# Kernel tuning notes

Measured on AMD Instinct MI355X. Metric: run time of the kernel, lower is better.

Reference implementation:

```python
"""Hybrid decoder trunk (DEPTH layers), parallel gated branches, Griffin-style merge.

Inputs:
  x: (BATCH, SEQ, D_MODEL) residual stream
  p: (DEPTH, BATCH, SEQ, PLE_DIM) per-layer input embeddings
  parameters stacked over a leading DEPTH axis (rpe_table and final_norm_g shared).
Each layer: h = RMSNorm(x); one combined input projection of h whose columns are
partitioned among (A) MoBA block-sparse attention q/k/v + SiLU gate path,
(B) sliding-window GQA with sinks q/k/v + SiLU gate path, (C) conv + RG-LRU
input + SiLU gate path, and 3 per-channel sigmoid merge gates. Each branch output
(BRANCH_WIDTH wide) is multiplied by SiLU(gate path), projected to D_MODEL,
weighted by its sigmoid merge gate, summed, passed through one output projection
and added to x. Then x += sigmoid(RMSNorm(x) W_pg) * (p[i] W_pp).
A T5 relative-position bias table (32 buckets x all attention heads) is shared by
all layers and added to the logits of both attention branches.
Output: RMSNorm(x_final), shape (BATCH, SEQ, D_MODEL).
"""
import math
import jax, jax.numpy as jnp
from jax import lax
import numpy as np


D_MODEL = 2048
BATCH = 4
SEQ = 4096
DEPTH = 2

PLE_DIM = 256
N_BRANCH = 3
BRANCH_WIDTH = D_MODEL // 2
A_HEADS = 8
A_HEAD_DIM = BRANCH_WIDTH // A_HEADS
MOBA_BLOCK = 256
MOBA_TOPK = 3
MOBA_CHUNK = 32
B_Q_HEADS = 16
B_KV_HEADS = 4
B_HEAD_DIM = BRANCH_WIDTH // B_Q_HEADS
B_KV_WIDTH = B_KV_HEADS * B_HEAD_DIM
WINDOW = 128
C_BLOCKS = 8
C_BLOCK_DIM = BRANCH_WIDTH // C_BLOCKS
CONV_WIDTH = 4
LRU_C = 8.0
RPE_BUCKETS = 32
RPE_MAX_DIST = 128
RPE_HEADS = A_HEADS + B_Q_HEADS
EPS = 1e-6
NEG = -1e30
IN_SPLIT_SIZES = (BRANCH_WIDTH, BRANCH_WIDTH, BRANCH_WIDTH, BRANCH_WIDTH,
                  BRANCH_WIDTH, B_KV_WIDTH, B_KV_WIDTH, BRANCH_WIDTH,
                  BRANCH_WIDTH, BRANCH_WIDTH,
                  N_BRANCH * D_MODEL)
IN_WIDTH = sum(IN_SPLIT_SIZES)


def rmsnorm(x, g):
    xf = x.astype(jnp.float32)
    y = xf * lax.rsqrt(jnp.mean(xf * xf, axis=-1, keepdims=True) + EPS)
    return (y * g.astype(jnp.float32)).astype(x.dtype)


def t5_bucket(dist):
    n = jnp.maximum(dist, 0)
    max_exact = RPE_BUCKETS // 2
    large = max_exact + (jnp.log(jnp.maximum(n, 1).astype(jnp.float32) / max_exact)
                         / math.log(RPE_MAX_DIST / max_exact)
                         * (RPE_BUCKETS - max_exact)).astype(jnp.int32)
    large = jnp.minimum(large, RPE_BUCKETS - 1)
    return jnp.where(n < max_exact, n, large)


def moba_attention(q, k, v, table):
    bsz, seq, nh, dh = q.shape
    L = MOBA_BLOCK
    nb = -(-seq // L)
    pad = nb * L - seq
    scale = dh ** -0.5
    qh = q.transpose(0, 2, 1, 3)
    kb = jnp.pad(k, ((0, 0), (0, pad), (0, 0), (0, 0))).reshape(bsz, nb, L, nh, dh).transpose(0, 3, 1, 2, 4)
    vb = jnp.pad(v, ((0, 0), (0, pad), (0, 0), (0, 0))).reshape(bsz, nb, L, nh, dh).transpose(0, 3, 1, 2, 4)
    qblk = jnp.arange(seq) // L
    n_sel = min(MOBA_TOPK, nb - 1)
    if n_sel > 0:
        kmean = jnp.mean(kb.astype(jnp.float32), axis=3)
        gate = jnp.einsum('bhsd,bhnd->bhsn', qh.astype(jnp.float32), kmean)
        past = jnp.arange(nb)[None, :] < qblk[:, None]
        gate = jnp.where(past, gate, NEG)
        _, sel = lax.top_k(gate, n_sel)
    bi = jnp.arange(bsz)[:, None, None, None]
    hi = jnp.arange(nh)[None, :, None, None]

    def chunk(c):
        start = c * MOBA_CHUNK
        qc = lax.dynamic_slice_in_dim(qh, start, MOBA_CHUNK, axis=2)
        qpos = start + jnp.arange(MOBA_CHUNK)
        j = start // L
        k_own = lax.dynamic_index_in_dim(kb, j, axis=2, keepdims=False)
        v_own = lax.dynamic_index_in_dim(vb, j, axis=2, keepdims=False)
        dist = qpos[:, None] - (j * L + jnp.arange(L))[None, :]
        s_own = jnp.einsum('bhcd,bhld->bhcl', qc, k_own, preferred_element_type=jnp.float32) * scale
        s_own = s_own + table[:, t5_bucket(dist)].astype(jnp.float32)
        s_own = jnp.where(dist >= 0, s_own, NEG)
        if n_sel == 0:
            p_own = jax.nn.softmax(s_own, axis=-1).astype(v.dtype)
            return jnp.einsum('bhcl,bhld->bhcd', p_own, v_own)
        idx = lax.dynamic_slice_in_dim(sel, start, MOBA_CHUNK, axis=2)
        k_g = kb[bi, hi, idx]
        v_g = vb[bi, hi, idx]
        dist_g = qpos[None, None, :, None, None] - (idx[..., None] * L + jnp.arange(L))
        s_g = jnp.einsum('bhcd,bhcnld->bhcnl', qc, k_g, preferred_element_type=jnp.float32) * scale
        s_g = s_g + table[hi[..., None], t5_bucket(dist_g)].astype(jnp.float32)
        s_g = jnp.where((idx < j)[..., None], s_g, NEG)
        logits = jnp.concatenate([s_g.reshape(bsz, nh, MOBA_CHUNK, n_sel * L), s_own], axis=-1)
        p = jax.nn.softmax(logits, axis=-1).astype(v.dtype)
        p_g = p[..., :n_sel * L].reshape(bsz, nh, MOBA_CHUNK, n_sel, L)
        p_own = p[..., n_sel * L:]
        return (jnp.einsum('bhcnl,bhcnld->bhcd', p_g, v_g)
                + jnp.einsum('bhcl,bhld->bhcd', p_own, v_own))

    out = lax.map(chunk, jnp.arange(seq // MOBA_CHUNK))
    return out.transpose(1, 0, 3, 2, 4).reshape(bsz, seq, nh * dh)


def swa_attention(q, k, v, sinks, table):
    bsz, seq, hq, dh = q.shape
    hkv = k.shape[2]
    grp = hq // hkv
    W = WINDOW
    nb = seq // W
    scale = dh ** -0.5
    qb = q.reshape(bsz, nb, W, hkv, grp, dh)
    kb = k.reshape(bsz, nb, W, hkv, dh)
    vb = v.reshape(bsz, nb, W, hkv, dh)
    kband = jnp.concatenate([jnp.pad(kb, ((0, 0), (1, 0), (0, 0), (0, 0), (0, 0)))[:, :-1], kb], axis=2)
    vband = jnp.concatenate([jnp.pad(vb, ((0, 0), (1, 0), (0, 0), (0, 0), (0, 0)))[:, :-1], vb], axis=2)
    s = jnp.einsum('bnqhgd,bnlhd->bhgnql', qb, kband, preferred_element_type=jnp.float32) * scale
    koff = jnp.arange(2 * W) - W
    dist = jnp.arange(W)[:, None] - koff[None, :]
    bias = table[t5_bucket(dist)].transpose(2, 0, 1).reshape(hkv, grp, 1, W, 2 * W)
    s = s + bias.astype(jnp.float32)
    kpos = jnp.arange(nb)[:, None, None] * W + koff[None, None, :]
    mask = (dist >= 0)[None] & (dist < W)[None] & (kpos >= 0)
    s = jnp.where(mask, s, NEG)
    sink_col = jnp.broadcast_to(sinks.astype(jnp.float32).reshape(1, hkv, grp, 1, 1, 1), s.shape[:-1] + (1,))
    p = jax.nn.softmax(jnp.concatenate([s, sink_col], axis=-1), axis=-1)[..., :-1].astype(v.dtype)
    out = jnp.einsum('bhgnql,bnlhd->bnqhgd', p, vband)
    return out.reshape(bsz, seq, hq * dh)


def rglru_branch(xc, conv_w, conv_b, w_r, b_r, w_i, b_i, lam):
    bsz, seq, ch = xc.shape
    conv = lax.conv_general_dilated(xc, conv_w.reshape(CONV_WIDTH, 1, ch), window_strides=(1,),
                                    padding=[(CONV_WIDTH - 1, 0)], dimension_numbers=('NWC', 'WIO', 'NWC'),
                                    feature_group_count=ch) + conv_b
    xb = conv.reshape(bsz, seq, C_BLOCKS, C_BLOCK_DIM)
    r = jax.nn.sigmoid((jnp.einsum('bsnc,ncd->bsnd', xb, w_r).reshape(bsz, seq, ch) + b_r).astype(jnp.float32))
    i = jax.nn.sigmoid((jnp.einsum('bsnc,ncd->bsnd', xb, w_i).reshape(bsz, seq, ch) + b_i).astype(jnp.float32))
    log_a = -LRU_C * r * jax.nn.softplus(-lam.astype(jnp.float32))
    a = jnp.exp(log_a)
    b = jnp.sqrt(jnp.maximum(-jnp.expm1(2.0 * log_a), 0.0)) * (i * conv.astype(jnp.float32))

    def combine(left, right):
        a1, b1 = left
        a2, b2 = right
        return a1 * a2, a2 * b1 + b2

    _, h = lax.associative_scan(combine, (a, b), axis=1)
    return h.astype(xc.dtype)


def mixer_layer(x, p_i, rpe_table, norm_g, w_in, sinks, conv_w, conv_b, w_r, b_r, w_i, b_i, lam,
                w_br, w_out, ple_norm_g, w_pg, w_pp):
    bsz, seq, _ = x.shape
    h = rmsnorm(x, norm_g)
    proj = h @ w_in
    cuts = [int(c) for c in np.cumsum(IN_SPLIT_SIZES)[:-1]]
    qa, ka, va, ga, qb, kb, vb, gb, xc, gc, mg = jnp.split(proj, cuts, axis=-1)
    ya = moba_attention(qa.reshape(bsz, seq, A_HEADS, A_HEAD_DIM), ka.reshape(bsz, seq, A_HEADS, A_HEAD_DIM),
                        va.reshape(bsz, seq, A_HEADS, A_HEAD_DIM), rpe_table[:, :A_HEADS].T)
    yb = swa_attention(qb.reshape(bsz, seq, B_Q_HEADS, B_HEAD_DIM), kb.reshape(bsz, seq, B_KV_HEADS, B_HEAD_DIM),
                       vb.reshape(bsz, seq, B_KV_HEADS, B_HEAD_DIM), sinks, rpe_table[:, A_HEADS:])
    yc = rglru_branch(xc, conv_w, conv_b, w_r, b_r, w_i, b_i, lam)
    y = jnp.stack([ya * jax.nn.silu(ga), yb * jax.nn.silu(gb), yc * jax.nn.silu(gc)], axis=2)
    y_d = jnp.einsum('bsnc,ncd->bsnd', y, w_br)
    gates = jax.nn.sigmoid(mg.reshape(bsz, seq, N_BRANCH, D_MODEL))
    merged = jnp.einsum('bsnd,bsnd->bsd', gates, y_d)
    x = x + merged @ w_out
    x = x + jax.nn.sigmoid(rmsnorm(x, ple_norm_g) @ w_pg) * (p_i @ w_pp)
    return x


def setup_inputs(seed: int = 0) -> dict:
    key = jax.random.key(seed)
    ks = jax.random.split(key, 20)
    f32 = jnp.float32
    nrm = lambda k, shape, s: jax.random.normal(k, shape, f32) * s
    a8 = jax.random.uniform(ks[12], (DEPTH, BRANCH_WIDTH), f32, 0.9, 0.999)
    a = a8 ** (1.0 / LRU_C)
    lam = jnp.log(a) - jnp.log1p(-a)
    return {
        'x': nrm(ks[0], (BATCH, SEQ, D_MODEL), 1.0),
        'p': nrm(ks[1], (DEPTH, BATCH, SEQ, PLE_DIM), 1.0),
        'rpe_table': nrm(ks[2], (RPE_BUCKETS, RPE_HEADS), 0.1),
        'norm_g': 1.0 + nrm(ks[3], (DEPTH, D_MODEL), 0.02),
        'w_in': nrm(ks[4], (DEPTH, D_MODEL, IN_WIDTH), D_MODEL ** -0.5),
        'sinks': nrm(ks[5], (DEPTH, B_Q_HEADS), 0.5),
        'conv_w': nrm(ks[6], (DEPTH, CONV_WIDTH, BRANCH_WIDTH), CONV_WIDTH ** -0.5),
        'conv_b': nrm(ks[7], (DEPTH, BRANCH_WIDTH), 0.01),
        'w_r': nrm(ks[8], (DEPTH, C_BLOCKS, C_BLOCK_DIM, C_BLOCK_DIM), C_BLOCK_DIM ** -0.5),
        'b_r': nrm(ks[9], (DEPTH, BRANCH_WIDTH), 0.01),
        'w_i': nrm(ks[10], (DEPTH, C_BLOCKS, C_BLOCK_DIM, C_BLOCK_DIM), C_BLOCK_DIM ** -0.5),
        'b_i': nrm(ks[11], (DEPTH, BRANCH_WIDTH), 0.01),
        'lam': lam,
        'w_br': nrm(ks[13], (DEPTH, N_BRANCH, BRANCH_WIDTH, D_MODEL), BRANCH_WIDTH ** -0.5),
        'w_out': nrm(ks[14], (DEPTH, D_MODEL, D_MODEL), D_MODEL ** -0.5),
        'ple_norm_g': 1.0 + nrm(ks[15], (DEPTH, D_MODEL), 0.02),
        'w_pg': nrm(ks[16], (DEPTH, D_MODEL, D_MODEL), D_MODEL ** -0.5),
        'w_pp': nrm(ks[17], (DEPTH, PLE_DIM, D_MODEL), PLE_DIM ** -0.5),
        'final_norm_g': 1.0 + nrm(ks[18], (D_MODEL,), 0.02),
    }


def reference(x, p, rpe_table, norm_g, w_in, sinks, conv_w, conv_b, w_r, b_r, w_i, b_i, lam,
              w_br, w_out, ple_norm_g, w_pg, w_pp, final_norm_g):
    for i in range(DEPTH):
        x = mixer_layer(x, p[i], rpe_table, norm_g[i], w_in[i], sinks[i], conv_w[i], conv_b[i],
                        w_r[i], b_r[i], w_i[i], b_i[i], lam[i], w_br[i], w_out[i],
                        ple_norm_g[i], w_pg[i], w_pp[i])
    return rmsnorm(x, final_norm_g)
```

## Files before the change

### kernel.hip

```cpp
#include <hip/hip_runtime.h>
#include <hip/hip_cooperative_groups.h>
#include <cstdio>
#include <cstdint>
namespace cg = cooperative_groups;

#define LAS __attribute__((address_space(3)))
typedef unsigned short bf16_t;
typedef short bf16x8 __attribute__((ext_vector_type(8)));
typedef float f32x4 __attribute__((ext_vector_type(4)));
typedef float f32x2 __attribute__((ext_vector_type(2)));
typedef float f32x16 __attribute__((ext_vector_type(16)));
typedef unsigned u32x4 __attribute__((ext_vector_type(4)));
typedef unsigned u32x2 __attribute__((ext_vector_type(2)));
typedef __bf16 bf16x2_t __attribute__((ext_vector_type(2)));

constexpr int BATCH = 4, SEQ = 4096, DM = 2048, M = BATCH * SEQ, DEPTH = 2, PLE = 256;
constexpr int NIN = 14848, NA = 8704, NG = 6144;
constexpr int C_QA = 0, C_KA = 1024, C_VA = 2048, C_GA = 3072, C_QB = 4096, C_KB = 5120, C_VB = 5376, C_GB = 5632, C_XC = 6656, C_GC = 7680;
constexpr float EPS = 1e-6f, LOG2E = 1.4426950408889634f, NEGF = -1e30f;

constexpr size_t SZ_WIN = (size_t)DEPTH * NIN * DM * 2, SZ_WBR = (size_t)DEPTH * 3 * DM * 1024 * 2, SZ_WSQ = (size_t)DEPTH * DM * DM * 2;
constexpr size_t SZ_WPP = (size_t)DEPTH * DM * PLE * 2, SZ_WRI = (size_t)DEPTH * 8 * 128 * 128 * 2;
constexpr int N8 = 10752, NB16 = 4096;
constexpr size_t OFF_WIN = 0, OFF_WIN8 = OFF_WIN, OFF_WINB = OFF_WIN8 + (size_t)DEPTH * N8 * DM, OFF_XB8 = OFF_WINB + (size_t)DEPTH * NB16 * DM * 2, OFF_WBR = OFF_WIN + SZ_WIN, OFF_WOUT = OFF_WBR + SZ_WBR, OFF_WPG = OFF_WOUT + SZ_WSQ, OFF_WPP = OFF_WPG + SZ_WSQ;
// ... 522 lines not shown
    float ps_ = 0.f; \
    _Pragma("unroll") for (int r = 0; r < 16; ++r) { p0[r] = __builtin_amdgcn_exp2f(p0[r] - m); p1[r] = __builtin_amdgcn_exp2f(p1[r] - m); ps_ += p0[r] + p1[r]; } \
    l += ps_; \
    pw[0] = (u32x4){pk2(p0[0], p0[1]), pk2(p0[2], p0[3]), pk2(p0[4], p0[5]), pk2(p0[6], p0[7])}; \
    pw[1] = (u32x4){pk2(p0[8], p0[9]), pk2(p0[10], p0[11]), pk2(p0[12], p0[13]), pk2(p0[14], p0[15])}; \
    pw[2] = (u32x4){pk2(p1[0], p1[1]), pk2(p1[2], p1[3]), pk2(p1[4], p1[5]), pk2(p1[6], p1[7])}; \
    pw[3] = (u32x4){pk2(p1[8], p1[9]), pk2(p1[10], p1[11]), pk2(p1[12], p1[13]), pk2(p1[14], p1[15])}; } while (0)

__device__ __forceinline__ void moba_load_q(bf16x8 (&qr)[8], const Ptrs& P, size_t qrow, int h, int hi) {
#pragma unroll
    for (int ks = 0; ks < 8; ++ks) qr[ks] = *(const bf16x8*)(P.PA() + qrow * NA + C_QA + h * 128 + ks * 16 + hi * 8);
}
__device__ __forceinline__ void moba_list_item(const Ptrs& P, int bh, int j) {
    const int tid = opq((P.wave << 6) | lane_id()), lane = tid & 63, wid = __builtin_amdgcn_readfirstlane(tid >> 6), r32 = lane & 31, hi = lane >> 5;
    const int b = bh >> 3, h = bh & 7, t = j * 256 + 32 * wid + r32;
    bf16x8 qr[8]; moba_load_q(qr, P, (size_t)(b * SEQ + t), h, hi);
    f32x16 ga = {};
#pragma unroll
    for (int ks = 0; ks < 8; ++ks) { const bf16x8 kf = *(const bf16x8*)(P.KM() + ((size_t)(bh * 16 + (r32 & 15))) * 128 + ks * 16 + hi * 8);
        ga = __builtin_amdgcn_mfma_f32_32x32x16_bf16(kf, qr[ks], ga, 0, 0, 0); }
    float g[16];
#pragma unroll
    for (int e = 0; e < 8; ++e) { const float mine = ga[e], oth = __shfl_xor(mine, 32);
        const float lo = hi ? oth : mine, hh = hi ? mine : oth;
        g[(e & 3) + 8 * (e >> 2)] = lo; g[4 + (e & 3) + 8 * (e >> 2)] = hh; }
    const float NI = -3.0e38f;
    unsigned sel = 0u;
#pragma unroll
    for (int pass = 0; pass < 3; ++pass) { float best = NI; int bi = -1;
#pragma unroll
        for (int n = 0; n < 16; ++n) { const bool ok = (n < j) && (((sel >> n) & 1u) == 0u) && (g[n] > best); best = ok ? g[n] : best; bi = ok ? n : bi; }
        if (bi >= 0) sel |= 1u << bi; }
    for (int n = 0; n < j; ++n) {
        const bool sb = (((sel >> n) & 1u) != 0u) && (hi == 0);
        const unsigned long long mk = __ballot(sb);
        if (mk != 0ull) {
            unsigned base = 0u;
            if (lane == 0) base = atomicAdd(P.SELCNT() + bh * 16 + n, (unsigned)__popcll(mk));
            base = (unsigned)__builtin_amdgcn_readfirstlane((int)base);
            if (sb) { const unsigned pos = base + (unsigned)__popcll(mk & ((1ull << lane) - 1ull)); const unsigned k = (unsigned)__popc(sel & ((1u << n) - 1u));
                if (pos < 4096u) P.LIST()[(size_t)(bh * 16 + n) * 4096 + pos] = (unsigned)t | (k << 12); }
        }
    }
}
__device__ __forceinline__ void moba_kv_item(LAS unsigned char* lds, const Ptrs& P, int bh, int n, int part, bool split) {
    const int tid = opq((P.wave << 6) | lane_id()), lane = tid & 63, wid = __builtin_amdgcn_readfirstlane(tid >> 6), r32 = lane & 31, hi = lane >> 5;
    const int b = bh >> 3, h = bh & 7;
    const float SC = 0.08838834764831845f * LOG2E;
    LAS unsigned char* kb = lds; LAS unsigned char* vb = lds + 69632; LAS float* lut = (LAS float*)(lds + 136192);
    if (tid < 129) lut[tid] = P.rpe[t5_bucket(tid) * 24 + h] * LOG2E;
    const float cbias = P.rpe[31 * 24 + h] * LOG2E;
    {   const int kr = tid >> 4, kc8 = tid & 15, vd = tid >> 5, vk8 = tid & 31;
        u32x4 rg[8], rv[8];
#pragma unroll
        for (int i = 0; i < 8; ++i) rg[i] = *(const u32x4*)(P.PA() + (size_t)(b * SEQ + n * 256 + kr + 32 * i) * NA + C_KA + h * 128 + kc8 * 8);
#pragma unroll
        for (int i = 0; i < 8; ++i) rv[i] = *(const u32x4*)(P.VTA() + ((size_t)(bh * 128 + vd + 16 * i)) * SEQ + n * 256 + vk8 * 8);
#pragma unroll
        for (int i = 0; i < 8; ++i) *(LAS u32x4*)(kb + (kr + 32 * i) * 272 + kc8 * 16) = rg[i];
#pragma unroll
        for (int i = 0; i < 8; ++i) { *(LAS u32x2*)(vb + (vd + 16 * i) * 520 + vk8 * 16) = (u32x2){rv[i].x, rv[i].y}; *(LAS u32x2*)(vb + (vd + 16 * i) * 520 + vk8 * 16 + 8) = (u32x2){rv[i].z, rv[i].w}; }
    }
    int cnt = (int)P.SELCNT()[bh * 16 + n]; cnt = cnt < 4096 ? cnt : 4096; cnt = __builtin_amdgcn_readfirstlane(cnt);
    int beg = 0, end = cnt;
    if (split) { int half = ((cnt >> 1) + 31) & ~31; half = half < cnt ? half : cnt; if (part == 0) end = half; else beg = half; }
    __syncthreads();
    const int ntile = (end - beg + 31) >> 5;
    const unsigned* list = P.LIST() + (size_t)(bh * 16 + n) * 4096;
    bf16x8 qn[8]; unsigned en = 0u; bool vn = false;
    if (wid < ntile) { const int idx = beg + wid * 32 + r32; vn = idx < end; en = list[vn ? idx : beg]; moba_load_q(qn, P, (size_t)(b * SEQ + (int)(en & 4095u)), h, hi); }
#pragma unroll 1
    for (int qt = wid; qt < ntile; qt += 8) {
        const bool valid = vn; const unsigned e = en;
        const int t = (int)(e & 4095u), k = (int)(e >> 12);
        bf16x8 qr[8];
#pragma unroll
        for (int ks = 0; ks < 8; ++ks) qr[ks] = qn[ks];
        if (qt + 8 < ntile) { const int idx = beg + (qt + 8) * 32 + r32; vn = idx < end; en = list[vn ? idx : beg]; moba_load_q(qn, P, (size_t)(b * SEQ + (int)(en & 4095u)), h, hi); }
        float m = NEGF, l = 0.f; f32x16 o[4]; o[0] = f32x16{}; o[1] = f32x16{}; o[2] = f32x16{}; o[3] = f32x16{};
        const bool allfar = (__ballot(t < n * 256 + 383) == 0ull);
#pragma unroll 1
        for (int kvt = 0; kvt < 4; ++kvt) {
            f32x16 p0 = {}, p1 = {};
__builtin_amdgcn_s_setprio(1);
#pragma unroll
            for (int ks = 0; ks < 8; ++ks) { const bf16x8 k0 = *(const LAS bf16x8*)(kb + (kvt * 64 + r32) * 272 + ks * 32 + hi * 16), k1 = *(const LAS bf16x8*)(kb + (kvt * 64 + 32 + r32) * 272 + ks * 32 + hi * 16);
                p0 = __builtin_amdgcn_mfma_f32_32x32x16_bf16(k0, qr[ks], p0, 0, 0, 0); p1 = __builtin_amdgcn_mfma_f32_32x32x16_bf16(k1, qr[ks], p1, 0, 0, 0); }
__builtin_amdgcn_s_setprio(0);
            if (allfar) {
#pragma unroll
                for (int r = 0; r < 16; ++r) { p0[r] = p0[r] * SC + cbias; p1[r] = p1[r] * SC + cbias; }
            } else {
                const int dbase = t - n * 256 - 64 * kvt;
#pragma unroll
                for (int g4 = 0; g4 < 4; ++g4) {
#pragma unroll
                    for (int e4 = 0; e4 < 4; ++e4) { const int r = 4 * g4 + e4; const int d0 = dbase - crow(r, hi), d1 = d0 - 32;
                        p0[r] = p0[r] * SC + lut[min(max(d0, 0), 128)]; p1[r] = p1[r] * SC + lut[min(max(d1, 0), 128)]; }
                    __builtin_amdgcn_sched_barrier(0);
                }
            }
            u32x4 pw[4];
            SOFTMAX_TILE(p0, p1, m, l, 4, o, pw);
__builtin_amdgcn_s_setprio(1);
#pragma unroll
            for (int sl = 0; sl < 4; ++sl)
#pragma unroll
                for (int dt = 0; dt < 4; ++dt) { const LAS unsigned char* vp = vb + (dt * 32 + r32) * 520 + (kvt * 64 + 16 * sl + 4 * hi) * 2;
                    const u32x2 lo = *(const LAS u32x2*)vp, hh = *(const LAS u32x2*)(vp + 16);
                    const u32x4 vf = {lo.x, lo.y, hh.x, hh.y};
                    o[dt] = __builtin_amdgcn_mfma_f32_32x32x16_bf16(__builtin_bit_cast(bf16x8, vf), __builtin_bit_cast(bf16x8, pw[sl]), o[dt], 0, 0, 0); }
__builtin_amdgcn_s_setprio(0);
        }
        const float lt = l + __shfl_xor(l, 32); const float inv = __builtin_amdgcn_rcpf(lt);
        if (valid) {
            const size_t slot = ((size_t)bh * SEQ + t) * 3 + k;
            if (hi == 0) *(f32x2*)(P.ML() + slot * 2) = (f32x2){m, lt};
            bf16_t* po = P.PO() + slot * 128;
#pragma unroll
            for (int dt = 0; dt < 4; ++dt)
#pragma unroll
                for (int g4 = 0; g4 < 4; ++g4) { const int d = 32 * dt + 8 * g4 + 4 * hi;
                    *(u32x2*)(po + d) = (u32x2){pk2(o[dt][4 * g4] * inv, o[dt][4 * g4 + 1] * inv), pk2(o[dt][4 * g4 + 2] * inv, o[dt][4 * g4 + 3] * inv)}; }
        }
    }
    __syncthreads();
}
__device__ __forceinline__ void moba_own_item(LAS unsigned char* lds, const Ptrs& P, int b, int h, int j) {
    const int tid = opq((P.wave << 6) | lane_id()), lane = tid & 63, wid = __builtin_amdgcn_readfirstlane(tid >> 6), r32 = lane & 31, hi = lane >> 5;
    const float SC = 0.08838834764831845f * LOG2E;
    LAS unsigned char* kb = lds; LAS unsigned char* vb = lds + 69632; LAS float* lut = (LAS float*)(lds + 136192);
    if (tid < 129) lut[tid] = P.rpe[t5_bucket(tid) * 24 + h] * LOG2E;
    const int bh = b * 8 + h;
    const int q_local = 32 * wid + r32, t = j * 256 + q_local; const size_t qrow = (size_t)(b * SEQ + t);
    bf16x8 qr[8]; moba_load_q(qr, P, qrow, h, hi);
    {   const int kr = tid >> 4, kc8 = tid & 15, vd = tid >> 5, vk8 = tid & 31;
        u32x4 rg[8], rv[8];
#pragma unroll
        for (int i = 0; i < 8; ++i) rg[i] = *(const u32x4*)(P.PA() + (size_t)(b * SEQ + j * 256 + kr + 32 * i) * NA + C_KA + h * 128 + kc8 * 8);
#pragma unroll
        for (int i = 0; i < 8; ++i) rv[i] = *(const u32x4*)(P.VTA() + ((size_t)(bh * 128 + vd + 16 * i)) * SEQ + j * 256 + vk8 * 8);
#pragma unroll
        for (int i = 0; i < 8; ++i) *(LAS u32x4*)(kb + (kr + 32 * i) * 272 + kc8 * 16) = rg[i];
#pragma unroll
        for (int i = 0; i < 8; ++i) { *(LAS u32x2*)(vb + (vd + 16 * i) * 520 + vk8 * 16) = (u32x2){rv[i].x, rv[i].y}; *(LAS u32x2*)(vb + (vd + 16 * i) * 520 + vk8 * 16 + 8) = (u32x2){rv[i].z, rv[i].w}; }
    }
    const int nsel = j < 3 ? j : 3;
    const size_t slot0 = ((size_t)bh * SEQ + t) * 3;
    float mk[3], lk[3];
#pragma unroll
    for (int k = 0; k < 3; ++k) { mk[k] = NEGF; lk[k] = 0.f;
        if (k < nsel) { const f32x2 v = *(const f32x2*)(P.ML() + (slot0 + k) * 2); mk[k] = v[0]; lk[k] = v[1]; } }
    __syncthreads();
    float m = NEGF, l = 0.f; f32x16 o[4]; o[0] = f32x16{}; o[1] = f32x16{}; o[2] = f32x16{}; o[3] = f32x16{};
    const int ntt = ((32 * wid + 31) >> 6) + 1;
#pragma unroll 1
    for (int tt = 0; tt < ntt; ++tt) {
        f32x16 p0 = {}, p1 = {};
__builtin_amdgcn_s_setprio(1);
#pragma unroll
        for (int ks = 0; ks < 8; ++ks) { const bf16x8 k0 = *(const LAS bf16x8*)(kb + (tt * 64 + r32) * 272 + ks * 32 + hi * 16), k1 = *(const LAS bf16x8*)(kb + (tt * 64 + 32 + r32) * 272 + ks * 32 + hi * 16);
            p0 = __builtin_amdgcn_mfma_f32_32x32x16_bf16(k0, qr[ks], p0, 0, 0, 0); p1 = __builtin_amdgcn_mfma_f32_32x32x16_bf16(k1, qr[ks], p1, 0, 0, 0); }
__builtin_amdgcn_s_setprio(0);
        const int dbase = q_local - 64 * tt;
#pragma unroll
        for (int g4 = 0; g4 < 4; ++g4) {
#pragma unroll
            for (int e4 = 0; e4 < 4; ++e4) { const int r = 4 * g4 + e4; const int d0 = dbase - crow(r, hi), d1 = d0 - 32;
                const float b0 = lut[min(max(d0, 0), 128)], b1 = lut[min(max(d1, 0), 128)];
                p0[r] = (d0 >= 0) ? p0[r] * SC + b0 : NEGF; p1[r] = (d1 >= 0) ? p1[r] * SC + b1 : NEGF; }
            __builtin_amdgcn_sched_barrier(0);
        }
        u32x4 pw[4];
        SOFTMAX_TILE(p0, p1, m, l, 4, o, pw);
__builtin_amdgcn_s_setprio(1);
#pragma unroll
        for (int sl = 0; sl < 4; ++sl)
#pragma unroll
            for (int dt = 0; dt < 4; ++dt) { const LAS unsigned char* vp = vb + (dt * 32 + r32) * 520 + (tt * 64 + 16 * sl + 4 * hi) * 2;
                const u32x2 lo = *(const LAS u32x2*)vp, hh = *(const LAS u32x2*)(vp + 16);
                const u32x4 vf = {lo.x, lo.y, hh.x, hh.y};
                o[dt] = __builtin_amdgcn_mfma_f32_32x32x16_bf16(__builtin_bit_cast(bf16x8, vf), __builtin_bit_cast(bf16x8, pw[sl]), o[dt], 0, 0, 0); }
__builtin_amdgcn_s_setprio(0);
    }
    float lown = l + __shfl_xor(l, 32);
    float Mx = m;
#pragma unroll
    for (int k = 0; k < 3; ++k) if (k < nsel) Mx = fmaxf(Mx, mk[k]);
    const float wo = __builtin_amdgcn_exp2f(m - Mx); float L = lown * wo;
#pragma unroll
    for (int dt = 0; dt < 4; ++dt) o[dt] *= wo;
#pragma unroll
    for (int k = 0; k < 3; ++k) if (k < nsel) { const float wk = lk[k] * __builtin_amdgcn_exp2f(mk[k] - Mx); L += wk;
        const bf16_t* po = P.PO() + (slot0 + k) * 128;
#pragma unroll
        for (int dt = 0; dt < 4; ++dt)
#pragma unroll
            for (int g4 = 0; g4 < 4; ++g4) { const u32x2 w = *(const u32x2*)(po + 32 * dt + 8 * g4 + 4 * hi);
                o[dt][4 * g4] += wk * bf_lo(w.x); o[dt][4 * g4 + 1] += wk * bf_hi(w.x); o[dt][4 * g4 + 2] += wk * bf_lo(w.y); o[dt][4 * g4 + 3] += wk * bf_hi(w.y); } }
    const float inv = __builtin_amdgcn_rcpf(L);
#pragma unroll
    for (int dt = 0; dt < 4; ++dt)
#pragma unroll
        for (int g4 = 0; g4 < 4; ++g4) { const int d = 32 * dt + 8 * g4 + 4 * hi;
            const u32x2 gw = *(const u32x2*)(P.PA() + qrow * NA + C_GA + h * 128 + d);
            const float i64 = inv * 16.f; int w8 = 0;
            w8 = __builtin_amdgcn_cvt_pk_fp8_f32(o[dt][4 * g4] * i64 * bf_lo(gw.x), o[dt][4 * g4 + 1] * i64 * bf_hi(gw.x), w8, false); w8 = __builtin_amdgcn_cvt_pk_fp8_f32(o[dt][4 * g4 + 2] * i64 * bf_lo(gw.y), o[dt][4 * g4 + 3] * i64 * bf_hi(gw.y), w8, true);
            *(unsigned*)(P.Y8() + qrow * 2048 + h * 128 + d) = (unsigned)w8; }
    __syncthreads();
}
__device__ const unsigned char MOBA_SCHED[8][3] = {{0 + 32, 9, 255}, {0 + 16 + 32, 10, 13}, {4, 11, 12}, {1 + 32, 8, 14}, {1 + 16 + 32, 7, 255}, {5, 3 + 32, 255}, {2 + 32, 6, 255}, {2 + 16 + 32, 3 + 16 + 32, 255}};

__device__ __forceinline__ void swa_item(LAS unsigned char* lds, const Ptrs& P, int l, int b, int hk, int qblk) {
    const int tid = opq((P.wave << 6) | lane_id()), lane = tid & 63, wid = __builtin_amdgcn_readfirstlane(tid >> 6), r32 = lane & 31, hi = lane >> 5;
    const float SC = 0.125f * LOG2E;
    LAS unsigned char* kb = lds; LAS unsigned char* vb = lds + 36864; LAS float* lut = (LAS float*)(lds + 70144);
    const int kvbase = qblk * 128 - 128;
#pragma unroll
    for (int i = 0; i < 4; ++i) { const int r = (tid >> 3) + 64 * i, c8 = tid & 7, kv = kvbase + r;
        u32x4 w = {0u, 0u, 0u, 0u};
        if (kv >= 0) w = *(const u32x4*)(P.PA() + (size_t)(b * SEQ + kv) * NA + C_KB + hk * 64 + c8 * 8);
        *(LAS u32x4*)(kb + r * 144 + c8 * 16) = w; }
#pragma unroll
    for (int i = 0; i < 4; ++i) { const int d = (tid >> 5) + 16 * i, k8 = tid & 31, kv = kvbase + k8 * 8;
        u32x4 w = {0u, 0u, 0u, 0u};
        if (kv >= 0) w = *(const u32x4*)(P.VTB() + ((size_t)((b * 4 + hk) * 64 + d)) * SEQ + kv);
        *(LAS u32x2*)(vb + d * 520 + k8 * 16) = (u32x2){w.x, w.y}; *(LAS u32x2*)(vb + d * 520 + k8 * 16 + 8) = (u32x2){w.z, w.w}; }
    { const int g = tid >> 7, dist = tid & 127; lut[tid] = P.rpe[t5_bucket(dist) * 24 + 8 + hk * 4 + g] * LOG2E; }
    const int g = wid >> 1, hq = hk * 4 + g;
    const float sink2 = P.sinks[l * 16 + hq] * LOG2E;
    bf16x8 qrs[2][4];
#pragma unroll
    for (int qs = 0; qs < 2; ++qs)
#pragma unroll
        for (int ks = 0; ks < 4; ++ks) qrs[qs][ks] = *(const bf16x8*)(P.PA() + (size_t)(b * SEQ + qblk * 128 + 32 * (2 * (wid & 1) + qs) + r32) * NA + C_QB + hq * 64 + ks * 16 + hi * 8);
    __syncthreads();
#pragma unroll
    for (int qs = 0; qs < 2; ++qs) {
        const int qq = 2 * (wid & 1) + qs, q_local = 32 * qq + r32; const size_t qrow = (size_t)(b * SEQ + qblk * 128 + q_local);
        bf16x8 qr[4];
#pragma unroll
        for (int ks = 0; ks < 4; ++ks) qr[ks] = qrs[qs][ks];
        float m = NEGF, lsum = 0.f; f32x16 o[2]; o[0] = f32x16{}; o[1] = f32x16{};
        const int tk_hi = (32 * qq + 159) >> 6, tk_lo = (32 * qq + 1) >> 6;
#pragma unroll 1
        for (int tk = tk_hi; tk >= tk_lo; --tk) {
            f32x16 p0 = {}, p1 = {};
__builtin_amdgcn_s_setprio(1);
#pragma unroll
            for (int ks = 0; ks < 4; ++ks) { const bf16x8 k0 = *(const LAS bf16x8*)(kb + (tk * 64 + r32) * 144 + ks * 32 + hi * 16), k1 = *(const LAS bf16x8*)(kb + (tk * 64 + 32 + r32) * 144 + ks * 32 + hi * 16);
                p0 = __builtin_amdgcn_mfma_f32_32x32x16_bf16(k0, qr[ks], p0, 0, 0, 0); p1 = __builtin_amdgcn_mfma_f32_32x32x16_bf16(k1, qr[ks], p1, 0, 0, 0); }
__builtin_amdgcn_s_setprio(0);
            const int dbase = 128 + q_local - tk * 64;
#pragma unroll
            for (int r = 0; r < 16; ++r) { const int d0 = dbase - crow(r, hi), d1 = d0 - 32;
                const int rb0 = tk * 64 + crow(r, hi), rb1 = rb0 + 32;
                const bool v0 = (d0 >= 0) && (d0 < 128) && (qblk > 0 || rb0 >= 128), v1 = (d1 >= 0) && (d1 < 128) && (qblk > 0 || rb1 >= 128);
                const float b0 = lut[g * 128 + (d0 & 127)], b1 = lut[g * 128 + (d1 & 127)];
                p0[r] = v0 ? p0[r] * SC + b0 : NEGF; p1[r] = v1 ? p1[r] * SC + b1 : NEGF; }
            u32x4 pw[4];
            SOFTMAX_TILE(p0, p1, m, lsum, 2, o, pw);
__builtin_amdgcn_s_setprio(1);
#pragma unroll
            for (int dt = 0; dt < 2; ++dt)
#pragma unroll
                for (int s = 0; s < 4; ++s) { const LAS unsigned char* vp = vb + (dt * 32 + r32) * 520 + (tk * 64 + 16 * s + 4 * hi) * 2;
                    const u32x2 lo = *(const LAS u32x2*)vp, hh = *(const LAS u32x2*)(vp + 16);
                    const u32x4 vf = {lo.x, lo.y, hh.x, hh.y};
                    o[dt] = __builtin_amdgcn_mfma_f32_32x32x16_bf16(__builtin_bit_cast(bf16x8, vf), __builtin_bit_cast(bf16x8, pw[s]), o[dt], 0, 0, 0); }
__builtin_amdgcn_s_setprio(0);
        }
        const float lt = lsum + __shfl_xor(lsum, 32) + __builtin_amdgcn_exp2f(sink2 - m); const float inv = __builtin_amdgcn_rcpf(lt);
#pragma unroll
        for (int dt = 0; dt < 2; ++dt)
#pragma unroll
            for (int g4 = 0; g4 < 4; ++g4) { const int d = 32 * dt + 8 * g4 + 4 * hi;
                const u32x2 gw = *(const u32x2*)(P.PA() + qrow * NA + C_GB + hq * 64 + d);
                const float i64 = inv * 16.f; int w8 = 0;
                w8 = __builtin_amdgcn_cvt_pk_fp8_f32(o[dt][4 * g4] * i64 * bf_lo(gw.x), o[dt][4 * g4 + 1] * i64 * bf_hi(gw.x), w8, false); w8 = __builtin_amdgcn_cvt_pk_fp8_f32(o[dt][4 * g4 + 2] * i64 * bf_lo(gw.y), o[dt][4 * g4 + 3] * i64 * bf_hi(gw.y), w8, true);
                *(unsigned*)(P.Y8() + qrow * 2048 + 1024 + hq * 64 + d) = (unsigned)w8; }
    }
    __syncthreads();
}

#define XB_TMO      128
#define XB_XCNT(j)  (256  + 64 * (j))
#define XB_XSUB(j)  (1280 + 64 * (j))
#define XB_XGEN(j)  (2304 + 64 * (j))
#define XB_TOP      3328
#define XB_TOPGEN   3392
#define XCD_BAR_WORDS 3456
#define XB_SPIN_CAP (1u << 18)

__device__ __forceinline__ unsigned xb_ld(unsigned* p)              { return __hip_atomic_load(p, __ATOMIC_RELAXED, __HIP_MEMORY_SCOPE_AGENT); }
__device__ __forceinline__ unsigned xb_add(unsigned* p, unsigned v) { return __hip_atomic_fetch_add(p, v, __ATOMIC_RELAXED, __HIP_MEMORY_SCOPE_AGENT); }
__device__ __forceinline__ unsigned xb_xcc_id() { return (unsigned)__builtin_amdgcn_s_getreg((3 << 11) | 20) & 0xFu; }
#define XB_SPIN(cond, bar) do { unsigned _sp = 0; while (cond) { __builtin_amdgcn_s_sleep(1); \
    if ((++_sp & 255u) == 0u) { if (xb_ld(&(bar)[XB_TMO])) break; if (_sp > XB_SPIN_CAP) { atomicAdd(&(bar)[XB_TMO], 1u); break; } } } } while (0)

struct XcdBarrier {
    unsigned* bar; unsigned x; int wave;
    volatile LAS unsigned* st;
};

__device__ __forceinline__ XcdBarrier xcd_barrier_post(unsigned* bar, volatile LAS unsigned* st, int wave) {
    XcdBarrier b; b.bar = bar; b.x = xb_xcc_id(); b.st = st; b.wave = wave;
    if (wave == 0 && lane_id() == 0) (void)xb_add(&bar[XB_XCNT(b.x)], 1u);
    return b;
}
__device__ __forceinline__ void xcd_barrier_complete(unsigned* bar, unsigned x, unsigned& nloc, unsigned& nx) {
    const unsigned G = gridDim.x * gridDim.y * gridDim.z;
    unsigned sum, cnt, mine, sp = 0u;
    for (;;) {
        sum = 0u; cnt = 0u; mine = 0u;
#pragma unroll
        for (unsigned j = 0; j < 16; ++j) { const unsigned c = xb_ld(&bar[XB_XCNT(j)]); sum += c; cnt += (c > 0u) ? 1u : 0u; mine = (j == x) ? c : mine; }
        if (sum == G) break;
        __builtin_amdgcn_s_sleep(1);
        if ((++sp & 255u) == 0u) { if (xb_ld(&bar[XB_TMO])) break; if (sp > XB_SPIN_CAP) { atomicAdd(&bar[XB_TMO], 1u); break; } }
    }
    nloc = mine > 0u ? mine : 1u; nx = cnt > 0u ? cnt : 1u;
}

__device__ __forceinline__ void xcd_barrier(const XcdBarrier& b) {
    asm volatile("s_waitcnt vmcnt(0)" ::: "memory");
    __syncthreads();
    if (b.wave == 0 && lane_id() == 0) {
        unsigned* bar = launder_s(b.bar);
        __builtin_amdgcn_s_waitcnt(0);
        unsigned nloc = b.st[0], nx = b.st[1];
        if (nloc == 0u) { xcd_barrier_complete(bar, b.x, nloc, nx); b.st[0] = nloc; b.st[1] = nx; }
        const unsigned old = xb_add(&bar[XB_XSUB(b.x)], 1u);
        const unsigned gen = old / nloc;
        if (old + 1u == (gen + 1u) * nloc) {
            __builtin_amdgcn_fence(__ATOMIC_RELEASE, "agent");
            asm volatile("s_waitcnt vmcnt(0)" ::: "memory");
            const unsigned og = xb_add(&bar[XB_TOP], 1u);
            const unsigned tg = og / nx;
            if (og + 1u == (tg + 1u) * nx) xb_add(&bar[XB_TOPGEN], 1u);
            else XB_SPIN(xb_ld(&bar[XB_TOPGEN]) == tg, bar);
            __builtin_amdgcn_fence(__ATOMIC_ACQUIRE, "agent");
            xb_add(&bar[XB_XGEN(b.x)], 1u);
            asm volatile("s_waitcnt vmcnt(0)" ::: "memory");
        } else {
            XB_SPIN(xb_ld(&bar[XB_XGEN(b.x)]) == gen, bar);
            __builtin_amdgcn_fence(__ATOMIC_ACQUIRE, "agent");
            asm volatile("s_waitcnt vmcnt(0)" ::: "memory");
        }
    }
    __syncthreads();
}

template <int l> __device__ __forceinline__ void layer_phases(LAS unsigned char* lds, Ptrs& P, const XcdBarrier& xbar, KArgs kargs, const int lo, const int hi, const int lane0, const int wave, const int G0, const int bx0) {
// ... 80 lines not shown
              pg8::EpiMerge E{P.GT(), P.MG(), 1.f};
              pg8::gemm_phase<pg8::EpiMerge, pg8::ZFixed, true, false>(lds, g, S, E); }
#endif
        }
        SEAM(pb + 5);
        if (IN(pb + 6)) {
            PHASE_BEGIN();
            { pg8::Gemm g{P.MG(), P.WOUT() + (size_t)l * DM * DM, DM, DM, DM, 0, 0, P.wave}; pg8::StaticOrder S; S.init(M, DM, G, bx);
              pg8::EpiOut E{l == 0 ? P.x : P.out, P.X1(), P.XB1(), P.SSQ() + (size_t)(1 + 2 * l) * M};
#ifndef NO_P4
              pg8::gemm_phase<pg8::EpiOut, pg8::StaticOrder, true>(lds, g, S, E);
#endif
            }
            { pg8::Gemm g{P.PB() + (size_t)l * M * PLE, P.WPP() + (size_t)l * DM * PLE, PLE, PLE, PLE, 0, 0, P.wave}; pg8::StaticOrder S; S.init(M, DM, G, bx);
              pg8::EpiPlain E{P.T(), DM};
#ifndef NO_P4T
              pg8::gemm_phase<pg8::EpiPlain, pg8::StaticOrder, true>(lds, g, S, E);
#endif
            }
        }
        SEAM(pb + 6);
        if (IN(pb + 7)) {
            PHASE_BEGIN();
            pg8::Gemm g{P.XB1(), P.WPG() + (size_t)l * DM * DM, DM, DM, DM, 0, 0, P.wave}; pg8::StaticOrder S; S.init(M, DM, G, bx);
            pg8::EpiPle E{P.X1(), P.T(), P.SSQ() + (size_t)(1 + 2 * l) * M, P.out, P.XB(), P.XB8(), P.SSQ() + (size_t)(2 + 2 * l) * M, l + 1 < DEPTH};
#ifndef NO_P5
            pg8::gemm_phase<pg8::EpiPle, pg8::StaticOrder, true>(lds, g, S, E);
#endif
        }
        SEAM(pb + 7);

#undef IN
#undef SEAM
#undef PHASE_BEGIN
}

constexpr int NPH = 18;

__global__ void __launch_bounds__(NTHR, 2) fwd_kernel(Args args) {
    extern __shared__ __attribute__((aligned(16))) unsigned char lds_raw[];
    LAS unsigned char* lds = (LAS unsigned char*)lds_raw;
    cg::grid_group grid = cg::this_grid();
    const int tid = threadIdx.x, lane0 = tid & 63, wave = __builtin_amdgcn_readfirstlane(tid >> 6);
    const int G0 = gridDim.x, bx0 = blockIdx.x;
#define PHASE_BEGIN() P.reload(launder_s(kargs)); const int G = sopq(G0), bx = sopq(bx0); const int lane = opq(lane_id()); const int gw = bx * 8 + wave, NGW = G * 8; (void)gw; (void)NGW; (void)lane
    unsigned char* ws = args.ws;
    Ptrs P;
    KArgs kargs = (KArgs)__builtin_amdgcn_kernarg_segment_ptr();
    P.wave = wave;
    const int lo = args.ph_lo, hi = args.ph_hi;
    volatile LAS unsigned* bst = (volatile LAS unsigned*)(lds + LDS_BYTES - 64);
    if (tid < 2) bst[tid] = 0u;
    __syncthreads();
    const XcdBarrier xbar = xcd_barrier_post((unsigned*)(ws + OFF_BAR), bst, wave);
    if (hi > 1000) grid.sync();
#define IN(k) (lo <= (k) && (k) < hi)
#define SEAM(k) do { if (IN(k) && IN((k) + 1)) xcd_barrier(xbar); } while (0)

#ifndef REP_P0
#define REP_P0 1
#endif
    if (IN(0)) for (int rep0 = 0; rep0 < REP_P0; ++rep0) {
        PHASE_BEGIN();
        LAS float* scr = (LAS float*)(lds + wave * 16640);
        for (int l = 0; l < DEPTH; ++l) {
            { const float* wl = P.w_in + (size_t)l * DM * NIN; const float* ng = P.norm_g + l * DM;
              unsigned char* w8 = P.WIN8() + (size_t)l * N8 * DM; bf16_t* wb = P.WINB() + (size_t)l * NB16 * DM;
              transpose_matrix<true>(wl + 2048, DM, 4608, NIN, w8, ng, 64.f, scr, gw, NGW, lane);
              transpose_matrix<true>(wl + 8704, DM, 6144, NIN, w8 + (size_t)4608 * DM, ng, 64.f, scr, gw, NGW, lane);
              transpose_matrix(wl, DM, 2048, NIN, wb, ng, 1.f, scr, gw, NGW, lane);
              transpose_matrix(wl + 6656, DM, 2048, NIN, wb + (size_t)2048 * DM, ng, 1.f, scr, gw, NGW, lane); }
            for (int z = 0; z < 2; ++z) transpose_matrix<true>(P.w_br + (size_t)(l * 3 + z) * 1024 * DM, 1024, DM, DM, P.WBR8() + (size_t)(l * 2 + z) * DM * 1024, nullptr, 32.f, scr, gw, NGW, lane);
            transpose_matrix(P.w_br + (size_t)(l * 3 + 2) * 1024 * DM, 1024, DM, DM, P.WBR() + (size_t)(l * 3 + 2) * DM * 1024, nullptr, 1.f, scr, gw, NGW, lane);
            transpose_matrix(P.w_out + (size_t)l * DM * DM, DM, DM, DM, P.WOUT() + (size_t)l * DM * DM, nullptr, 1.f, scr, gw, NGW, lane);
            transpose_matrix(P.w_pg + (size_t)l * DM * DM, DM, DM, DM, P.WPG() + (size_t)l * DM * DM, P.ple_g + l * DM, 1.f, scr, gw, NGW, lane);
            transpose_matrix(P.w_pp + (size_t)l * PLE * DM, PLE, DM, DM, P.WPP() + (size_t)l * DM * PLE, nullptr, 1.f, scr, gw, NGW, lane);
            for (int n = 0; n < 8; ++n) {
                transpose_matrix(P.w_r + (size_t)(l * 8 + n) * 16384, 128, 128, 128, P.WR() + (size_t)(l * 8 + n) * 16384, nullptr, 1.f, scr, gw, NGW, lane);
                transpose_matrix(P.w_i + (size_t)(l * 8 + n) * 16384, 128, 128, 128, P.WI() + (size_t)(l * 8 + n) * 16384, nullptr, 1.f, scr, gw, NGW, lane);
            }
        }
        for (int mrow = gw; mrow < M; mrow += NGW) {
            const f32x4* xr = (const f32x4*)(P.x + (size_t)mrow * DM) + lane; u32x2* ob = (u32x2*)(P.XB() + (size_t)mrow * DM) + lane; unsigned* o8 = (unsigned*)(P.XB8() + (size_t)mrow * DM) + lane; float s = 0.f;
#pragma unroll
            for (int jv = 0; jv < 8; ++jv) { const f32x4 v = xr[64 * jv]; s += (v[0] * v[0] + v[1] * v[1]) + (v[2] * v[2] + v[3] * v[3]); ob[64 * jv] = (u32x2){pk2(v[0], v[1]), pk2(v[2], v[3])};
                int q = 0; q = __builtin_amdgcn_cvt_pk_fp8_f32(v[0] * 8.f, v[1] * 8.f, q, false); q = __builtin_amdgcn_cvt_pk_fp8_f32(v[2] * 8.f, v[3] * 8.f, q, true); o8[64 * jv] = (unsigned)q; }
            s = wave_sum(s);
            if (lane == 0) P.SSQ()[mrow] = s;
        }
        for (size_t i = (size_t)bx * NTHR + tid; i < (size_t)DEPTH * M * PLE / 8; i += (size_t)G * NTHR) {
            const f32x4 v0 = *(const f32x4*)(P.p + i * 8), v1 = *(const f32x4*)(P.p + i * 8 + 4);
            *(u32x4*)(P.PB() + i * 8) = (u32x4){pk2(v0[0], v0[1]), pk2(v0[2], v0[3]), pk2(v1[0], v1[1]), pk2(v1[2], v1[3])}; }
        for (int i = bx * NTHR + tid; i < 4 * M; i += G * NTHR) P.SSQ()[M + i] = 0.f;
    }
    SEAM(0);

    layer_phases<0>(lds, P, xbar, kargs, lo, hi, lane0, wave, G0, bx0);
    layer_phases<1>(lds, P, xbar, kargs, lo, hi, lane0, wave, G0, bx0);
    if (IN(17)) {
        PHASE_BEGIN();
        for (int mrow = gw; mrow < M; mrow += NGW) {
            const float rs = rsqrtf(P.SSQ()[(size_t)4 * M + mrow] * (1.f / DM) + EPS);
            f32x4* xr = (f32x4*)(P.out + (size_t)mrow * DM) + lane; const f32x4* gr = (const f32x4*)P.fin_g + lane;
#pragma unroll
            for (int jv = 0; jv < 8; ++jv) { const f32x4 v = xr[64 * jv], gg = gr[64 * jv]; xr[64 * jv] = v * rs * gg; }
        }
    }
#undef IN
#undef SEAM
}

extern "C" void kernel_launch(void* const* d_in, const int* in_sizes, int n_in, void* d_out, int out_size, void* d_ws, size_t ws_size, hipStream_t stream) {
    static int grid = 0;
    if (grid == 0) {
        if (n_in != 19 || out_size != M * DM || ws_size < WS_END) { fprintf(stderr, "kernel_launch: unexpected problem (n_in %d, out %d, ws %zu < %zu)\n", n_in, out_size, ws_size, (size_t)WS_END); grid = -1; return; }
        int dev = 0, cus = 0, per_cu = 0;
        (void)hipGetDevice(&dev); (void)hipDeviceGetAttribute(&cus, hipDeviceAttributeMultiprocessorCount, dev);
        (void)hipFuncSetAttribute((const void*)fwd_kernel, hipFuncAttributeMaxDynamicSharedMemorySize, LDS_BYTES);
        if (hipOccupancyMaxActiveBlocksPerMultiprocessor(&per_cu, (const void*)fwd_kernel, NTHR, LDS_BYTES) != hipSuccess || per_cu < 1) per_cu = 1;
        (void)hipGetLastError();
        grid = cus > 0 ? cus : 256;
    }
    if (grid < 0) return;
    (void)hipMemsetAsync((unsigned char*)d_ws + OFF_BAR, 0, BAR_BYTES, stream);
    Args a{};
    for (int i = 0; i < 19; ++i) a.in[i] = (const float*)d_in[i];
    a.out = (float*)d_out; a.ws = (unsigned char*)d_ws; a.ph_lo = 0; a.ph_hi = NPH;
    void* params[] = {&a};
    hipError_t e = hipLaunchCooperativeKernel((const void*)fwd_kernel, dim3(grid), dim3(NTHR), params, LDS_BYTES, stream);
    if (e != hipSuccess) fprintf(stderr, "cooperative launch failed: %s (grid %d)\n", hipGetErrorString(e), grid);
}
```

Baseline: 3.485 ms.

## Drop MFMA setprio hints and batch loads in prologue and final-norm loops

Removes the s_setprio raise/lower pairs around the QK and PV MFMA loops in the MoBA and sliding-window attention kernels. It also restructures three memory-bound loops (x conversion, p bf16 conversion, final RMSNorm) so that all loads are issued before use, processing two rows or four strides at a time to raise memory-level parallelism. This costs more registers in those phases. Dropping the priority hints may change how the waves interleave on the matrix units.

```diff
diff --git a/kernel.hip b/kernel.hip
--- a/kernel.hip
+++ b/kernel.hip
@@ -628,11 +628,9 @@
 #pragma unroll 1
         for (int kvt = 0; kvt < 4; ++kvt) {
             f32x16 p0 = {}, p1 = {};
-__builtin_amdgcn_s_setprio(1);
 #pragma unroll
             for (int ks = 0; ks < 8; ++ks) { const bf16x8 k0 = *(const LAS bf16x8*)(kb + (kvt * 64 + r32) * 272 + ks * 32 + hi * 16), k1 = *(const LAS bf16x8*)(kb + (kvt * 64 + 32 + r32) * 272 + ks * 32 + hi * 16);
                 p0 = __builtin_amdgcn_mfma_f32_32x32x16_bf16(k0, qr[ks], p0, 0, 0, 0); p1 = __builtin_amdgcn_mfma_f32_32x32x16_bf16(k1, qr[ks], p1, 0, 0, 0); }
-__builtin_amdgcn_s_setprio(0);
             if (allfar) {
 #pragma unroll
                 for (int r = 0; r < 16; ++r) { p0[r] = p0[r] * SC + cbias; p1[r] = p1[r] * SC + cbias; }
@@ -648,7 +646,6 @@
             }
             u32x4 pw[4];
             SOFTMAX_TILE(p0, p1, m, l, 4, o, pw);
-__builtin_amdgcn_s_setprio(1);
 #pragma unroll
             for (int sl = 0; sl < 4; ++sl)
 #pragma unroll
@@ -656,7 +653,6 @@
                     const u32x2 lo = *(const LAS u32x2*)vp, hh = *(const LAS u32x2*)(vp + 16);
                     const u32x4 vf = {lo.x, lo.y, hh.x, hh.y};
                     o[dt] = __builtin_amdgcn_mfma_f32_32x32x16_bf16(__builtin_bit_cast(bf16x8, vf), __builtin_bit_cast(bf16x8, pw[sl]), o[dt], 0, 0, 0); }
-__builtin_amdgcn_s_setprio(0);
         }
         const float lt = l + __shfl_xor(l, 32); const float inv = __builtin_amdgcn_rcpf(lt);
         if (valid) {
@@ -703,11 +699,9 @@
 #pragma unroll 1
     for (int tt = 0; tt < ntt; ++tt) {
         f32x16 p0 = {}, p1 = {};
-__builtin_amdgcn_s_setprio(1);
 #pragma unroll
         for (int ks = 0; ks < 8; ++ks) { const bf16x8 k0 = *(const LAS bf16x8*)(kb + (tt * 64 + r32) * 272 + ks * 32 + hi * 16), k1 = *(const LAS bf16x8*)(kb + (tt * 64 + 32 + r32) * 272 + ks * 32 + hi * 16);
             p0 = __builtin_amdgcn_mfma_f32_32x32x16_bf16(k0, qr[ks], p0, 0, 0, 0); p1 = __builtin_amdgcn_mfma_f32_32x32x16_bf16(k1, qr[ks], p1, 0, 0, 0); }
-__builtin_amdgcn_s_setprio(0);
         const int dbase = q_local - 64 * tt;
 #pragma unroll
         for (int g4 = 0; g4 < 4; ++g4) {
@@ -719,7 +713,6 @@
         }
         u32x4 pw[4];
         SOFTMAX_TILE(p0, p1, m, l, 4, o, pw);
-__builtin_amdgcn_s_setprio(1);
 #pragma unroll
         for (int sl = 0; sl < 4; ++sl)
 #pragma unroll
@@ -727,7 +720,6 @@
                 const u32x2 lo = *(const LAS u32x2*)vp, hh = *(const LAS u32x2*)(vp + 16);
                 const u32x4 vf = {lo.x, lo.y, hh.x, hh.y};
                 o[dt] = __builtin_amdgcn_mfma_f32_32x32x16_bf16(__builtin_bit_cast(bf16x8, vf), __builtin_bit_cast(bf16x8, pw[sl]), o[dt], 0, 0, 0); }
-__builtin_amdgcn_s_setprio(0);
     }
     float lown = l + __shfl_xor(l, 32);
     float Mx = m;
@@ -792,11 +784,9 @@
 #pragma unroll 1
         for (int tk = tk_hi; tk >= tk_lo; --tk) {
             f32x16 p0 = {}, p1 = {};
-__builtin_amdgcn_s_setprio(1);
 #pragma unroll
             for (int ks = 0; ks < 4; ++ks) { const bf16x8 k0 = *(const LAS bf16x8*)(kb + (tk * 64 + r32) * 144 + ks * 32 + hi * 16), k1 = *(const LAS bf16x8*)(kb + (tk * 64 + 32 + r32) * 144 + ks * 32 + hi * 16);
                 p0 = __builtin_amdgcn_mfma_f32_32x32x16_bf16(k0, qr[ks], p0, 0, 0, 0); p1 = __builtin_amdgcn_mfma_f32_32x32x16_bf16(k1, qr[ks], p1, 0, 0, 0); }
-__builtin_amdgcn_s_setprio(0);
             const int dbase = 128 + q_local - tk * 64;
 #pragma unroll
             for (int r = 0; r < 16; ++r) { const int d0 = dbase - crow(r, hi), d1 = d0 - 32;
@@ -806,7 +796,6 @@
                 p0[r] = v0 ? p0[r] * SC + b0 : NEGF; p1[r] = v1 ? p1[r] * SC + b1 : NEGF; }
             u32x4 pw[4];
             SOFTMAX_TILE(p0, p1, m, lsum, 2, o, pw);
-__builtin_amdgcn_s_setprio(1);
 #pragma unroll
             for (int dt = 0; dt < 2; ++dt)
 #pragma unroll
@@ -814,7 +803,6 @@
                     const u32x2 lo = *(const LAS u32x2*)vp, hh = *(const LAS u32x2*)(vp + 16);
                     const u32x4 vf = {lo.x, lo.y, hh.x, hh.y};
                     o[dt] = __builtin_amdgcn_mfma_f32_32x32x16_bf16(__builtin_bit_cast(bf16x8, vf), __builtin_bit_cast(bf16x8, pw[s]), o[dt], 0, 0, 0); }
-__builtin_amdgcn_s_setprio(0);
         }
         const float lt = lsum + __shfl_xor(lsum, 32) + __builtin_amdgcn_exp2f(sink2 - m); const float inv = __builtin_amdgcn_rcpf(lt);
 #pragma unroll
@@ -1061,15 +1049,23 @@
         }
         for (int mrow = gw; mrow < M; mrow += NGW) {
             const f32x4* xr = (const f32x4*)(P.x + (size_t)mrow * DM) + lane; u32x2* ob = (u32x2*)(P.XB() + (size_t)mrow * DM) + lane; unsigned* o8 = (unsigned*)(P.XB8() + (size_t)mrow * DM) + lane; float s = 0.f;
-#pragma unroll
-            for (int jv = 0; jv < 8; ++jv) { const f32x4 v = xr[64 * jv]; s += (v[0] * v[0] + v[1] * v[1]) + (v[2] * v[2] + v[3] * v[3]); ob[64 * jv] = (u32x2){pk2(v[0], v[1]), pk2(v[2], v[3])};
+            f32x4 xv[8];
+#pragma unroll
+            for (int jv = 0; jv < 8; ++jv) xv[jv] = xr[64 * jv];
+#pragma unroll
+            for (int jv = 0; jv < 8; ++jv) { const f32x4 v = xv[jv]; s += (v[0] * v[0] + v[1] * v[1]) + (v[2] * v[2] + v[3] * v[3]); ob[64 * jv] = (u32x2){pk2(v[0], v[1]), pk2(v[2], v[3])};
                 int q = 0; q = __builtin_amdgcn_cvt_pk_fp8_f32(v[0] * 8.f, v[1] * 8.f, q, false); q = __builtin_amdgcn_cvt_pk_fp8_f32(v[2] * 8.f, v[3] * 8.f, q, true); o8[64 * jv] = (unsigned)q; }
             s = wave_sum(s);
             if (lane == 0) P.SSQ()[mrow] = s;
         }
-        for (size_t i = (size_t)bx * NTHR + tid; i < (size_t)DEPTH * M * PLE / 8; i += (size_t)G * NTHR) {
-            const f32x4 v0 = *(const f32x4*)(P.p + i * 8), v1 = *(const f32x4*)(P.p + i * 8 + 4);
-            *(u32x4*)(P.PB() + i * 8) = (u32x4){pk2(v0[0], v0[1]), pk2(v0[2], v0[3]), pk2(v1[0], v1[1]), pk2(v1[2], v1[3])}; }
+        {   const size_t NV = (size_t)DEPTH * M * PLE / 8, stride = (size_t)G * NTHR;
+            for (size_t i0 = (size_t)bx * NTHR + tid; i0 < NV; i0 += 4 * stride) {
+                f32x4 v0[4], v1[4];
+#pragma unroll
+                for (int u = 0; u < 4; ++u) { const size_t i = i0 + u * stride; if (i < NV) { v0[u] = *(const f32x4*)(P.p + i * 8); v1[u] = *(const f32x4*)(P.p + i * 8 + 4); } }
+#pragma unroll
+                for (int u = 0; u < 4; ++u) { const size_t i = i0 + u * stride; if (i < NV) *(u32x4*)(P.PB() + i * 8) = (u32x4){pk2(v0[u][0], v0[u][1]), pk2(v0[u][2], v0[u][3]), pk2(v1[u][0], v1[u][1]), pk2(v1[u][2], v1[u][3])}; }
+            } }
         for (int i = bx * NTHR + tid; i < 4 * M; i += G * NTHR) P.SSQ()[M + i] = 0.f;
     }
     SEAM(0);
@@ -1078,11 +1074,22 @@
     layer_phases<1>(lds, P, xbar, kargs, lo, hi, lane0, wave, G0, bx0);
     if (IN(17)) {
         PHASE_BEGIN();
-        for (int mrow = gw; mrow < M; mrow += NGW) {
-            const float rs = rsqrtf(P.SSQ()[(size_t)4 * M + mrow] * (1.f / DM) + EPS);
-            f32x4* xr = (f32x4*)(P.out + (size_t)mrow * DM) + lane; const f32x4* gr = (const f32x4*)P.fin_g + lane;
-#pragma unroll
-            for (int jv = 0; jv < 8; ++jv) { const f32x4 v = xr[64 * jv], gg = gr[64 * jv]; xr[64 * jv] = v * rs * gg; }
+        f32x4 gg[8];
+        { const f32x4* gr = (const f32x4*)P.fin_g + lane;
+#pragma unroll
+          for (int jv = 0; jv < 8; ++jv) gg[jv] = gr[64 * jv]; }
+        for (int mrow = gw; mrow < M; mrow += 2 * NGW) {
+            const int m1 = (mrow + NGW < M) ? mrow + NGW : mrow;
+            const float rs0 = rsqrtf(P.SSQ()[(size_t)4 * M + mrow] * (1.f / DM) + EPS), rs1 = rsqrtf(P.SSQ()[(size_t)4 * M + m1] * (1.f / DM) + EPS);
+            f32x4* x0 = (f32x4*)(P.out + (size_t)mrow * DM) + lane; f32x4* x1 = (f32x4*)(P.out + (size_t)m1 * DM) + lane;
+            f32x4 a[8], b[8];
+#pragma unroll
+            for (int jv = 0; jv < 8; ++jv) { a[jv] = x0[64 * jv]; b[jv] = x1[64 * jv]; }
+#pragma unroll
+            for (int jv = 0; jv < 8; ++jv) x0[64 * jv] = a[jv] * rs0 * gg[jv];
+            if (m1 != mrow) {
+#pragma unroll
+                for (int jv = 0; jv < 8; ++jv) x1[64 * jv] = b[jv] * rs1 * gg[jv]; }
         }
     }
 #undef IN
```

New measurement: 3.461 ms. About the same (-0.7%).
